# Performance work log

Measured on AMD Instinct MI355X. Metric: run time of the kernel, lower is better.

The kernel has to match this reference:

```python
import jax, jax.numpy as jnp
from jax import lax
import numpy as np

D_MODEL = 4096
BATCH = 4
SEQ = 4096
DEPTH = 2
DEC_BATCH = 2
DEC_SEQ = 4096

GRID_W = 64
PLE_DIM = 256
NA_HEADS = 16
NA_HEAD_DIM = 128
NA_WIDTH = NA_HEADS * NA_HEAD_DIM
NA_WIN_ROWS = 8
NA_WIN_COLS = 16
RET_HEADS = 8
RET_QK_DIM = 128
RET_V_DIM = 256
RET_QK_WIDTH = RET_HEADS * RET_QK_DIM
RET_V_WIDTH = RET_HEADS * RET_V_DIM
RET_CHUNK = 128
ROPE_BASE = 10000.0
EPS = 1e-6
SPLITS = (NA_WIDTH, NA_WIDTH, NA_WIDTH, NA_WIDTH,
          RET_QK_WIDTH, RET_QK_WIDTH, RET_V_WIDTH, RET_V_WIDTH,
          D_MODEL, D_MODEL)
IN_WIDTH = sum(SPLITS)


def rmsnorm(x, g):
    xf = x.astype(jnp.float32)
    y = xf * lax.rsqrt(jnp.mean(xf * xf, axis=-1, keepdims=True) + EPS)
    return (y * g.astype(jnp.float32)).astype(x.dtype)


def rotary(t, positions):
    half = t.shape[-1] // 2
    inv = ROPE_BASE ** (-jnp.arange(half, dtype=jnp.float32) / half)
    ang = positions.astype(jnp.float32)[:, None] * inv[None, :]
    cos = jnp.cos(ang)[None, :, None, :]
    sin = jnp.sin(ang)[None, :, None, :]
    t1 = t[..., :half].astype(jnp.float32)
    t2 = t[..., half:].astype(jnp.float32)
    return jnp.concatenate([t1 * cos - t2 * sin, t1 * sin + t2 * cos], axis=-1).astype(t.dtype)


def neighborhood_attention(q, k, v, rpb):
    B, S, _ = q.shape
    rows = S // GRID_W
    wr = min(NA_WIN_ROWS, rows)
    grid = lambda t: t.reshape(B, rows, GRID_W, NA_HEADS, NA_HEAD_DIM)
    qg, kg, vg = grid(q), grid(k), grid(v)
    cols = jnp.arange(GRID_W)
    col_start = jnp.clip(cols - NA_WIN_COLS // 2, 0, GRID_W - NA_WIN_COLS)
    col_valid = (cols[None, :] >= col_start[:, None]) & (cols[None, :] < col_start[:, None] + NA_WIN_COLS)
    col_idx = jnp.clip(cols[None, :] - cols[:, None] + NA_WIN_COLS - 1, 0, 2 * NA_WIN_COLS - 2)
    scale = NA_HEAD_DIM ** -0.5

    def one_row(r):
        rs = jnp.clip(r - wr // 2, 0, rows - wr)
        q_r = lax.dynamic_index_in_dim(qg, r, axis=1, keepdims=False)
        k_r = lax.dynamic_slice_in_dim(kg, rs, wr, axis=1)
        v_r = lax.dynamic_slice_in_dim(vg, rs, wr, axis=1)
        s = jnp.einsum('bqhd,bwkhd->bhqwk', q_r, k_r, preferred_element_type=jnp.float32) * scale
        row_idx = rs + jnp.arange(wr) - r + NA_WIN_ROWS - 1
        bias = rpb[:, row_idx][:, :, col_idx].transpose(0, 2, 1, 3)
        s = s + bias.astype(jnp.float32)[None]
        s = jnp.where(col_valid[None, None, :, None, :], s, -jnp.inf)
        p = jax.nn.softmax(s, axis=(-2, -1))
        return jnp.einsum('bhqwk,bwkhd->bqhd', p.astype(v_r.dtype), v_r)

    out = lax.map(one_row, jnp.arange(rows))
    return out.transpose(1, 0, 2, 3, 4).reshape(B, S, NA_WIDTH)


def chunkwise_retention(q, k, v, log_decay):
    B, H, N, C, dk = q.shape
    dv = v.shape[-1]
    pos = jnp.arange(C, dtype=jnp.float32)
    ld = log_decay[:, None]
    diff = pos[:, None] - pos[None, :]
    decay_mat = jnp.where(diff[None] >= 0, jnp.exp(ld[:, :, None] * jnp.maximum(diff, 0.0)[None]), 0.0)
    scores = jnp.einsum('bhncd,bhnsd->bhncs', q, k) * decay_mat[None, :, None]
    inner = jnp.einsum('bhncs,bhnse->bhnce', scores, v)
    q_decay = jnp.exp(ld * (pos[None, :] + 1.0))
    k_decay = jnp.exp(ld * (C - 1.0 - pos[None, :]))
    chunk_decay = jnp.exp(log_decay * C)
    kv = jnp.einsum('bhncd,hc,bhnce->bhnde', k, k_decay, v)

    def step(state, kv_n):
        return state * chunk_decay[None, :, None, None] + kv_n, state

    init = jnp.zeros((B, H, dk, dv), jnp.float32)
    _, prev = lax.scan(step, init, jnp.moveaxis(kv, 2, 0))
    prev = jnp.moveaxis(prev, 0, 2)
    cross = jnp.einsum('bhncd,bhnde->bhnce', q * q_decay[None, :, None, :, None], prev)
    return inner + cross


def retention_branch(q, k, v, log_decay_fwd, log_decay_bwd, gn_gain):
    B, S, _ = q.shape
    n_chunks = S // RET_CHUNK
    pos = jnp.arange(S)
    q = rotary(q.reshape(B, S, RET_HEADS, RET_QK_DIM), pos)
    k = rotary(k.reshape(B, S, RET_HEADS, RET_QK_DIM), pos) * (RET_QK_DIM ** -0.5)
    v4 = v.reshape(B, S, RET_HEADS, RET_V_DIM)
    chunk = lambda t: t.astype(jnp.float32).reshape(B, n_chunks, RET_CHUNK, RET_HEADS, -1).transpose(0, 3, 1, 2, 4)
    unchunk = lambda t: t.transpose(0, 2, 3, 1, 4).reshape(B, S, RET_HEADS, RET_V_DIM)
    flip = lambda t: jnp.flip(t, axis=1)
    ld_f = -jnp.abs(log_decay_fwd.astype(jnp.float32))
    ld_b = -jnp.abs(log_decay_bwd.astype(jnp.float32))
    fwd = unchunk(chunkwise_retention(chunk(q), chunk(k), chunk(v4), ld_f))
    bwd = flip(unchunk(chunkwise_retention(chunk(flip(q)), chunk(flip(k)), chunk(flip(v4)), ld_b)))
    o = fwd + bwd
    o = o * lax.rsqrt(jnp.mean(o * o, axis=-1, keepdims=True) + EPS)
    o = o * gn_gain.astype(jnp.float32).reshape(RET_HEADS, RET_V_DIM)
    return o.reshape(B, S, RET_V_WIDTH).astype(v.dtype)


def encoder_layer(x, p_i, w_in, ln_pre, ln_post, na_rpb, ret_ld_f, ret_ld_b, ret_gn,
                  w_proj_a, w_proj_b, w_out, w_ple, w_ple_gate):
    xn = rmsnorm(x, ln_pre)
    proj = xn @ w_in
    offsets = [int(o) for o in np.cumsum(SPLITS)[:-1]]
    na_q, na_k, na_v, na_g, r_q, r_k, r_v, r_g, gate_a, gate_b = jnp.split(proj, offsets, axis=-1)
    a = neighborhood_attention(na_q, na_k, na_v, na_rpb) * jax.nn.silu(na_g)
    b = retention_branch(r_q, r_k, r_v, ret_ld_f, ret_ld_b, ret_gn) * jax.nn.silu(r_g)
    merged = jax.nn.sigmoid(gate_a) * (a @ w_proj_a) + jax.nn.sigmoid(gate_b) * (b @ w_proj_b)
    x = x + rmsnorm(merged @ w_out, ln_post)
    x = x + jax.nn.sigmoid(x @ w_ple_gate) * (p_i @ w_ple)
    return x


def trunk(x, p, w_in, ln_pre, ln_post, na_rpb, ret_log_decay_fwd, ret_log_decay_bwd, ret_gn_gain,
          w_proj_a, w_proj_b, w_out, w_ple, w_ple_gate):
    for i in range(DEPTH):
        x = encoder_layer(x, p[i], w_in[i], ln_pre[i], ln_post[i], na_rpb[i],
                          ret_log_decay_fwd[i], ret_log_decay_bwd[i], ret_gn_gain[i],
                          w_proj_a[i], w_proj_b[i], w_out[i], w_ple[i], w_ple_gate[i])
    return x


def setup_inputs(seed: int = 0) -> dict:
    key = jax.random.key(seed)
    ks = jax.random.split(key, 17)
    f32 = jnp.float32
    nrm = lambda k, shape, s: jax.random.normal(k, shape, f32) * s
    base_ld = jnp.asarray(np.log(1.0 - 2.0 ** (-5.0 - np.arange(RET_HEADS))), f32)
    return {
        'x_prompt': nrm(ks[0], (BATCH, SEQ, D_MODEL), 1.0),
        'x_sample': nrm(ks[1], (DEC_BATCH, DEC_SEQ, D_MODEL), 1.0),
        'p_prompt': nrm(ks[2], (DEPTH, BATCH, SEQ, PLE_DIM), 1.0),
        'p_sample': nrm(ks[3], (DEPTH, DEC_BATCH, DEC_SEQ, PLE_DIM), 1.0),
        'w_in': nrm(ks[4], (DEPTH, D_MODEL, IN_WIDTH), D_MODEL ** -0.5),
        'ln_pre': 1.0 + nrm(ks[5], (DEPTH, D_MODEL), 0.02),
        'ln_post': 1.0 + nrm(ks[6], (DEPTH, D_MODEL), 0.02),
        'na_rpb': nrm(ks[7], (DEPTH, NA_HEADS, 2 * NA_WIN_ROWS - 1, 2 * NA_WIN_COLS - 1), 0.1),
        'ret_log_decay_fwd': base_ld[None] * (1.0 + nrm(ks[8], (DEPTH, RET_HEADS), 0.05)),
        'ret_log_decay_bwd': base_ld[None] * (1.0 + nrm(ks[9], (DEPTH, RET_HEADS), 0.05)),
        'ret_gn_gain': 1.0 + nrm(ks[10], (DEPTH, RET_V_WIDTH), 0.02),
        'w_proj_a': nrm(ks[11], (DEPTH, NA_WIDTH, D_MODEL), NA_WIDTH ** -0.5),
        'w_proj_b': nrm(ks[12], (DEPTH, RET_V_WIDTH, D_MODEL), RET_V_WIDTH ** -0.5),
        'w_out': nrm(ks[13], (DEPTH, D_MODEL, D_MODEL), D_MODEL ** -0.5),
        'w_ple': nrm(ks[14], (DEPTH, PLE_DIM, D_MODEL), PLE_DIM ** -0.5),
        'w_ple_gate': nrm(ks[15], (DEPTH, D_MODEL, D_MODEL), D_MODEL ** -0.5),
    }


def reference(x_prompt, x_sample, p_prompt, p_sample, w_in, ln_pre, ln_post, na_rpb,
              ret_log_decay_fwd, ret_log_decay_bwd, ret_gn_gain, w_proj_a, w_proj_b,
              w_out, w_ple, w_ple_gate):
    y_prompt = trunk(x_prompt, p_prompt, w_in, ln_pre, ln_post, na_rpb, ret_log_decay_fwd,
                     ret_log_decay_bwd, ret_gn_gain, w_proj_a, w_proj_b, w_out, w_ple, w_ple_gate)
    y_sample = trunk(x_sample, p_sample, w_in, ln_pre, ln_post, na_rpb, ret_log_decay_fwd,
                     ret_log_decay_bwd, ret_gn_gain, w_proj_a, w_proj_b, w_out, w_ple, w_ple_gate)
    return (y_prompt, y_sample)
```

## Files before the change

### kernel.hip

```cpp
#include <hip/hip_runtime.h>
#include <cstdio>
#include <cstdint>

#ifndef MK_MULTI
#define MK_MULTI 0
#endif
#ifndef PH_MASK
#define PH_MASK 0xFFFFF
#endif
#define PH_ON(b) ((PH_MASK >> (b)) & 1)

#define GAS __attribute__((address_space(1)))
#define LAS __attribute__((address_space(3)))
typedef unsigned short bf16;
typedef unsigned v4u __attribute__((ext_vector_type(4)));
typedef unsigned v2u __attribute__((ext_vector_type(2)));
typedef float f32x4 __attribute__((ext_vector_type(4)));
typedef float f32x2 __attribute__((ext_vector_type(2)));
typedef short bf16x8 __attribute__((ext_vector_type(8)));
typedef short s16x4 __attribute__((ext_vector_type(4)));

constexpr int DM = 4096, NTOK = 24576, NTOK_P = 16384, SEQ = 4096, NSEQ = 6, DEPTH = 2;
constexpr int INW = 22528, PLE = 256;
constexpr int LD_NA = 8192, LD_RT = 6144, LD_GT = 8192;
constexpr float EPS = 1e-6f;

constexpr size_t MiB = 1u << 20;
constexpr size_t WS_CTL = 0, CTL_ZERO_BYTES = 64 * 1024;
constexpr size_t WS_COS = 1 * MiB, WS_SIN = 2 * MiB, WS_RSTD = 3 * MiB, WS_PART = 4 * MiB, WS_PART2 = 10 * MiB;
constexpr size_t WS_WIN = 16 * MiB;
constexpr size_t WS_WPA = 368 * MiB, WS_WPB = 400 * MiB;
constexpr size_t WS_WOUT = 432 * MiB, WS_WG = 496 * MiB;
constexpr size_t WS_WPLE = 560 * MiB;
constexpr size_t WS_PB = 564 * MiB;
constexpr size_t WS_XBA = 588 * MiB, WS_XBB = 780 * MiB;
constexpr size_t WS_PNA = 972 * MiB;
constexpr size_t WS_PRT = 1356 * MiB;
constexpr size_t WS_PGT = 1644 * MiB;
constexpr size_t WS_AO = 2028 * MiB, WS_BO = 2124 * MiB;
constexpr size_t WS_MRG = 2220 * MiB, WS_Y = 2412 * MiB;
constexpr size_t WS_KVS = 2604 * MiB;
constexpr size_t WS_T = WS_PNA;
constexpr size_t WS_E = WS_PRT;
// ... 142 lines not shown
}

typedef float f32x4_ __attribute__((ext_vector_type(4)));
struct EpiG1 {
    bf16 *pna, *prt, *pgt; const float* rstd;
    __device__ __forceinline__ void operator()(const f32x4 (&acc)[2][2][4][2], const Unit& u, int wr, int wc, int fr, int fq) const {
        bf16* base; int ld, colt, act;
        if (u.pn < 32) { base = pna; ld = LD_NA; colt = u.pn * BM; act = (u.pn >= 24) ? 1 : 0; }
        else if (u.pn < 56) { base = prt; ld = LD_RT; colt = (u.pn - 32) * BM; act = (u.pn >= 48) ? 1 : 0; }
        else { base = pgt; ld = LD_GT; colt = (u.pn - 56) * BM; act = 2; }
        const int row0 = u.pm * BM + wr * 64 + fr, col0 = colt + wc * 32 + 8 * fq;
        float rsv[2][4];
#pragma unroll
        for (int ai = 0; ai < 2; ++ai)
#pragma unroll
            for (int m = 0; m < 4; ++m) rsv[ai][m] = rstd[row0 + ai * HALF + m * 16];
#pragma unroll
        for (int ai = 0; ai < 2; ++ai)
#pragma unroll
            for (int m = 0; m < 4; ++m) { const int row = row0 + ai * HALF + m * 16; const float rs = rsv[ai][m]; bf16* rowp = base + (size_t)row * ld + col0;
#pragma unroll
                for (int bj = 0; bj < 2; ++bj) { f32x4 v0 = acc[ai][bj][m][0] * rs, v1 = acc[ai][bj][m][1] * rs;
                    if (act != 0) {
#pragma unroll
                        for (int j = 0; j < 4; ++j) { const float s0 = sigmoidf_(v0[j]), s1 = sigmoidf_(v1[j]); v0[j] = (act == 1) ? v0[j] * s0 : s0; v1[j] = (act == 1) ? v1[j] * s1 : s1; } }
                    v4u w; w.x = pk2(v0[0], v0[1]); w.y = pk2(v0[2], v0[3]); w.z = pk2(v1[0], v1[1]); w.w = pk2(v1[2], v1[3]);
                    *(v4u*)(rowp + bj * HALF) = w; } }
    }
};
struct EpiG2 {
    const bf16* pgt; bf16* T; bf16* mrg;
    __device__ __forceinline__ void operator()(const f32x4 (&acc)[2][2][4][2], const Unit& u, int wr, int wc, int fr, int fq) const {
        const int row0 = u.pm * BM + wr * 64 + fr, col0 = u.pn * BM + wc * 32 + 8 * fq;
#pragma unroll
        for (int ai = 0; ai < 2; ++ai)
#pragma unroll
            for (int m = 0; m < 4; ++m) { const int row = row0 + ai * HALF + m * 16;
#pragma unroll
                for (int bj = 0; bj < 2; ++bj) { const int col = col0 + bj * HALF;
                    const v4u gt = *(const v4u*)(pgt + (size_t)row * LD_GT + u.pass * DM + col);
                    f32x4 v0 = acc[ai][bj][m][0], v1 = acc[ai][bj][m][1];
                    v0[0] *= bflo(gt.x); v0[1] *= bfhi(gt.x); v0[2] *= bflo(gt.y); v0[3] *= bfhi(gt.y); v1[0] *= bflo(gt.z); v1[1] *= bfhi(gt.z); v1[2] *= bflo(gt.w); v1[3] *= bfhi(gt.w);
                    bf16* dst = T + (size_t)row * DM + col;
                    if (u.pass == 1) { const v4u t = *(const v4u*)dst;
                        v0[0] += bflo(t.x); v0[1] += bfhi(t.x); v0[2] += bflo(t.y); v0[3] += bfhi(t.y); v1[0] += bflo(t.z); v1[1] += bfhi(t.z); v1[2] += bflo(t.w); v1[3] += bfhi(t.w);
                        dst = mrg + (size_t)row * DM + col; }
                    v4u w; w.x = pk2(v0[0], v0[1]); w.y = pk2(v0[2], v0[3]); w.z = pk2(v1[0], v1[1]); w.w = pk2(v1[2], v1[3]);
                    *(v4u*)dst = w; }
                asm volatile("" ::: "memory"); }
    }
};
template <bool STATS> struct EpiStore {
    bf16* O; float* part;
    __device__ __forceinline__ void operator()(const f32x4 (&acc)[2][2][4][2], const Unit& u, int wr, int wc, int fr, int fq) const {
        const int row0 = u.pm * BM + wr * 64 + fr, col0 = u.pn * BM + wc * 32 + 8 * fq;
#pragma unroll
        for (int ai = 0; ai < 2; ++ai)
#pragma unroll
            for (int m = 0; m < 4; ++m) { const int row = row0 + ai * HALF + m * 16; float ss = 0.f;
#pragma unroll
                for (int bj = 0; bj < 2; ++bj) { const f32x4 v0 = acc[ai][bj][m][0], v1 = acc[ai][bj][m][1];
                    if (STATS) ss += (v0[0] * v0[0] + v0[1] * v0[1]) + (v0[2] * v0[2] + v0[3] * v0[3]) + (v1[0] * v1[0] + v1[1] * v1[1]) + (v1[2] * v1[2] + v1[3] * v1[3]);
                    v4u w; w.x = pk2(v0[0], v0[1]); w.y = pk2(v0[2], v0[3]); w.z = pk2(v1[0], v1[1]); w.w = pk2(v1[2], v1[3]);
                    *(v4u*)(O + (size_t)row * DM + col0 + bj * HALF) = w; }
                if (STATS) { ss += __shfl_xor(ss, 16); ss += __shfl_xor(ss, 32); if (fq == 0) part[(size_t)row * 64 + u.pn * 4 + wc] = ss; } }
    }
};
struct EpiG4 {
    float* xio; const bf16* E; bf16* xb; float* part;
    __device__ __forceinline__ void operator()(const f32x4 (&acc)[2][2][4][2], const Unit& u, int wr, int wc, int fr, int fq) const {
        const int row0 = u.pm * BM + wr * 64 + fr, col0 = u.pn * BM + wc * 32 + 8 * fq;
#pragma unroll
        for (int ai = 0; ai < 2; ++ai)
#pragma unroll
            for (int m = 0; m < 4; ++m) { const int row = row0 + ai * HALF + m * 16; float ss = 0.f;
#pragma unroll
                for (int bj = 0; bj < 2; ++bj) { const size_t off = (size_t)row * DM + col0 + bj * HALF;
                    const v4u e = *(const v4u*)(E + off); const f32x4 x0 = *(const f32x4*)(xio + off), x1 = *(const f32x4*)(xio + off + 4);
                    const f32x4 a0 = acc[ai][bj][m][0], a1 = acc[ai][bj][m][1]; f32x4 v0, v1;
                    v0[0] = x0[0] + sigmoidf_(a0[0]) * bflo(e.x); v0[1] = x0[1] + sigmoidf_(a0[1]) * bfhi(e.x); v0[2] = x0[2] + sigmoidf_(a0[2]) * bflo(e.y); v0[3] = x0[3] + sigmoidf_(a0[3]) * bfhi(e.y);
                    v1[0] = x1[0] + sigmoidf_(a1[0]) * bflo(e.z); v1[1] = x1[1] + sigmoidf_(a1[1]) * bfhi(e.z); v1[2] = x1[2] + sigmoidf_(a1[2]) * bflo(e.w); v1[3] = x1[3] + sigmoidf_(a1[3]) * bfhi(e.w);
                    ss += (v0[0] * v0[0] + v0[1] * v0[1]) + (v0[2] * v0[2] + v0[3] * v0[3]) + (v1[0] * v1[0] + v1[1] * v1[1]) + (v1[2] * v1[2] + v1[3] * v1[3]);
                    *(f32x4*)(xio + off) = v0; *(f32x4*)(xio + off + 4) = v1;
                    v4u w; w.x = pk2(v0[0], v0[1]); w.y = pk2(v0[2], v0[3]); w.z = pk2(v1[0], v1[1]); w.w = pk2(v1[2], v1[3]);
                    *(v4u*)(xb + off) = w; }
                ss += __shfl_xor(ss, 16); ss += __shfl_xor(ss, 32); if (fq == 0) part[(size_t)row * 64 + u.pn * 4 + wc] = ss;
                asm volatile("" ::: "memory"); }
    }
};
}

#define XB_TMO      128
#define XB_XCNT(j)  (256  + 64 * (j))
#define XB_XSUB(j)  (1280 + 64 * (j))
#define XB_XGEN(j)  (2304 + 64 * (j))
#define XB_TOP      3328
#define XB_TOPGEN   3392
#define XCD_BAR_WORDS 3456
#define XB_SPIN_CAP (1u << 22)
__device__ __forceinline__ unsigned xb_ld(unsigned* p)              { return __hip_atomic_load(p, __ATOMIC_RELAXED, __HIP_MEMORY_SCOPE_AGENT); }
__device__ __forceinline__ unsigned xb_add(unsigned* p, unsigned v) { return __hip_atomic_fetch_add(p, v, __ATOMIC_RELAXED, __HIP_MEMORY_SCOPE_AGENT); }
__device__ __forceinline__ unsigned xb_xcc_id() { return (unsigned)__builtin_amdgcn_s_getreg((3 << 11) | 20) & 0xFu; }
#define XB_SPIN(cond, bar) do { unsigned _sp = 0; while (cond) { __builtin_amdgcn_s_sleep(1); \
    if ((++_sp & 255u) == 0u) { if (xb_ld(&(bar)[XB_TMO])) break; if (_sp > XB_SPIN_CAP) { atomicAdd(&(bar)[XB_TMO], 1u); break; } } } } while (0)
struct XcdBarrier { unsigned* bar; unsigned x; volatile LAS unsigned* st; };
__device__ __forceinline__ XcdBarrier xcd_barrier_post(unsigned* bar, volatile LAS unsigned* st) {
    XcdBarrier b; b.bar = bar; b.x = xb_xcc_id(); b.st = st;
    if (threadIdx.x == 0) (void)xb_add(&bar[XB_XCNT(b.x)], 1u);
    return b;
}
__device__ __forceinline__ void xcd_barrier_complete(unsigned* bar, unsigned x, unsigned& nloc, unsigned& nx) {
    const unsigned G = gridDim.x * gridDim.y * gridDim.z;
    unsigned sum, cnt, mine, sp = 0u;
    for (;;) {
        sum = 0u; cnt = 0u; mine = 0u;
#pragma unroll
        for (unsigned j = 0; j < 16; ++j) { const unsigned c = xb_ld(&bar[XB_XCNT(j)]); sum += c; cnt += (c > 0u) ? 1u : 0u; mine = (j == x) ? c : mine; }
        if (sum == G) break;
        __builtin_amdgcn_s_sleep(1);
        if ((++sp & 255u) == 0u) { if (xb_ld(&bar[XB_TMO])) break; if (sp > XB_SPIN_CAP) { atomicAdd(&bar[XB_TMO], 1u); break; } }
    }
    nloc = mine > 0u ? mine : 1u; nx = cnt > 0u ? cnt : 1u;
}
__device__ __forceinline__ void xcd_barrier(const XcdBarrier& b) {
    asm volatile("s_waitcnt vmcnt(0)" ::: "memory");
    __syncthreads();
    if (threadIdx.x == 0) {
        unsigned* bar = b.bar;
        __builtin_amdgcn_s_waitcnt(0);
        unsigned nloc = b.st[0], nx = b.st[1];
        if (nloc == 0u) { xcd_barrier_complete(bar, b.x, nloc, nx); b.st[0] = nloc; b.st[1] = nx; }
        const unsigned old = xb_add(&bar[XB_XSUB(b.x)], 1u);
        const unsigned gen = old / nloc;
        if (old + 1u == (gen + 1u) * nloc) {
            __builtin_amdgcn_fence(__ATOMIC_RELEASE, "agent");
            asm volatile("s_waitcnt vmcnt(0)" ::: "memory");
            const unsigned og = xb_add(&bar[XB_TOP], 1u);
            const unsigned tg = og / nx;
            if (og + 1u == (tg + 1u) * nx) xb_add(&bar[XB_TOPGEN], 1u);
            else XB_SPIN(xb_ld(&bar[XB_TOPGEN]) == tg, bar);
            __builtin_amdgcn_fence(__ATOMIC_ACQUIRE, "agent");
            xb_add(&bar[XB_XGEN(b.x)], 1u);
            asm volatile("s_waitcnt vmcnt(0)" ::: "memory");
        } else {
            XB_SPIN(xb_ld(&bar[XB_XGEN(b.x)]) == gen, bar);
            __builtin_amdgcn_fence(__ATOMIC_ACQUIRE, "agent");
            asm volatile("s_waitcnt vmcnt(0)" ::: "memory");
        }
    }
    __syncthreads();
}

struct Args { const float* in[16]; float* out; unsigned char* ws; int ph_lo, ph_hi; };
struct Frame {
    LAS unsigned char* lds; unsigned char* ws; const float* xp; const float* xs; const float* prm; float* out;
    int tid, lane, wave, vcu, G, bx;
};
enum { I_XP = 0, I_XS, I_PP, I_PS, I_WIN, I_LNPRE, I_LNPOST, I_RPB, I_LDF, I_LDB, I_GN, I_WPA, I_WPB, I_WOUT, I_WPLE, I_WG };

__device__ __forceinline__ void p0_transpose_item(const float* W, int K, int N, bf16* WT, const float* scale, LAS float* scr, int item, int lane) {
    const int nblk = N / 32, kb = item / nblk, nb = item % nblk, k0 = 64 * kb, n0 = 32 * nb;
#pragma unroll 8
    for (int i = 0; i < 32; ++i) { const int kk = 2 * i + (lane >> 5); float v = W[(size_t)(k0 + kk) * N + n0 + (lane & 31)]; if (scale) v *= scale[k0 + kk]; scr[kk * 33 + (lane & 31)] = v; }
    LDS_WAIT(); asm volatile("" ::: "memory");
    const int c = lane & 7;
#pragma unroll
    for (int j = 0; j < 4; ++j) { const int n = (lane >> 3) + 8 * j; const LAS float* s = scr + (8 * c) * 33 + n;
        v4u o; o.x = pk2(s[0 * 33], s[1 * 33]); o.y = pk2(s[2 * 33], s[3 * 33]); o.z = pk2(s[4 * 33], s[5 * 33]); o.w = pk2(s[6 * 33], s[7 * 33]);
        *(v4u*)(WT + (size_t)(n0 + n) * K + k0 + 8 * c) = o; }
    LDS_WAIT(); asm volatile("" ::: "memory");
}
__device__ __forceinline__ void p0_prologue(Frame& F, const Args& A) {
    LAS float* scr = (LAS float*)(F.lds + F.wave * 16384);
    const int gw = F.vcu * 8 + F.wave, NGW = F.G * 8;
    constexpr int I_IN = (DM / 64) * (INW / 32), I_PA = (2048 / 64) * (DM / 32), I_O = (DM / 64) * (DM / 32), I_PL = (PLE / 64) * (DM / 32);
    constexpr int PER_L = I_IN + 2 * I_PA + 2 * I_O + I_PL;
    for (int it = gw; it < 2 * PER_L; it += NGW) {
        const int L = it / PER_L; int r = it - L * PER_L;
        if (r < I_IN) { p0_transpose_item(A.in[I_WIN] + (size_t)L * DM * INW, DM, INW, (bf16*)(F.ws + WS_WIN) + (size_t)L * INW * DM, A.in[I_LNPRE] + L * DM, scr, r, F.lane); continue; } r -= I_IN;
        if (r < I_PA) { p0_transpose_item(A.in[I_WPA] + (size_t)L * 2048 * DM, 2048, DM, (bf16*)(F.ws + WS_WPA) + (size_t)L * DM * 2048, nullptr, scr, r, F.lane); continue; } r -= I_PA;
        if (r < I_PA) { p0_transpose_item(A.in[I_WPB] + (size_t)L * 2048 * DM, 2048, DM, (bf16*)(F.ws + WS_WPB) + (size_t)L * DM * 2048, nullptr, scr, r, F.lane); continue; } r -= I_PA;
        if (r < I_O) { p0_transpose_item(A.in[I_WOUT] + (size_t)L * DM * DM, DM, DM, (bf16*)(F.ws + WS_WOUT) + (size_t)L * DM * DM, nullptr, scr, r, F.lane); continue; } r -= I_O;
        if (r < I_O) { p0_transpose_item(A.in[I_WG] + (size_t)L * DM * DM, DM, DM, (bf16*)(F.ws + WS_WG) + (size_t)L * DM * DM, nullptr, scr, r, F.lane); continue; } r -= I_O;
        p0_transpose_item(A.in[I_WPLE] + (size_t)L * PLE * DM, PLE, DM, (bf16*)(F.ws + WS_WPLE) + (size_t)L * DM * PLE, nullptr, scr, r, F.lane);
    }
    float* rstd = (float*)(F.ws + WS_RSTD); bf16* xb = (bf16*)(F.ws + WS_XBA);
    for (int m = gw; m < NTOK; m += NGW) {
        const float* xr = (m < NTOK_P) ? A.in[I_XP] + (size_t)m * DM : A.in[I_XS] + (size_t)(m - NTOK_P) * DM;
        float s = 0.f;
#pragma unroll 4
        for (int j = 0; j < 16; ++j) { const f32x4 v = *(const f32x4*)(xr + j * 256 + F.lane * 4); s += (v[0] * v[0] + v[1] * v[1]) + (v[2] * v[2] + v[3] * v[3]);
            v2u w; w.x = pk2(v[0], v[1]); w.y = pk2(v[2], v[3]); *(v2u*)(xb + (size_t)m * DM + j * 256 + F.lane * 4) = w; }
        s = wave_sum(s);
        if (F.lane == 0) rstd[m] = 1.0f / sqrtf(s * (1.0f / DM) + EPS);
    }
    bf16* pb = (bf16*)(F.ws + WS_PB);
    for (int i = gw * 64 + F.lane; i < 2 * NTOK * (PLE / 4); i += NGW * 64) {
        const int L = i / (NTOK * (PLE / 4)), r = i - L * (NTOK * (PLE / 4)), m = r / (PLE / 4), c4 = r % (PLE / 4);
        const float* src = (m < NTOK_P) ? A.in[I_PP] + ((size_t)L * NTOK_P + m) * PLE : A.in[I_PS] + ((size_t)L * (NTOK - NTOK_P) + (m - NTOK_P)) * PLE;
        const f32x4 v = *(const f32x4*)(src + c4 * 4); v2u w; w.x = pk2(v[0], v[1]); w.y = pk2(v[2], v[3]);
        *(v2u*)(pb + ((size_t)L * NTOK + m) * PLE + c4 * 4) = w;
    }
    { float* prm = (float*)(F.ws + WS_PRM);
      for (int i = gw * 64 + F.lane; i < PRM_N; i += NGW * 64) {
          float v;
          if (i < PRM_LDF) v = A.in[I_RPB][i]; else if (i < PRM_LDB) v = A.in[I_LDF][i - PRM_LDF]; else if (i < PRM_GN) v = A.in[I_LDB][i - PRM_LDB];
          else if (i < PRM_LNPOST) v = A.in[I_GN][i - PRM_GN]; else v = A.in[I_LNPOST][i - PRM_LNPOST];
          prm[i] = v; } }
    float* ct = (float*)(F.ws + WS_COS); float* st = (float*)(F.ws + WS_SIN);
    for (int i = gw * 64 + F.lane; i < SEQ * 64; i += NGW * 64) {
        const int pos = i >> 6, k = i & 63;
        const float inv = __builtin_amdgcn_exp2f(-(float)k * 0.20762050593046014f);
        const float ang = (float)pos * inv;
        const float n = rintf(ang * 0.15915494f);
        const float fr_ = __builtin_fmaf(ang, 0.15915494f, -n) + ang * 6.4206e-9f;
        ct[i] = __builtin_amdgcn_cosf(fr_); st[i] = __builtin_amdgcn_sinf(fr_);
    }
// ... 264 lines not shown
#pragma unroll
        for (int tb = 0; tb < 8; ++tb) {
            float ss = 0.f;
#pragma unroll
            for (int blk = 0; blk < 2; ++blk) { const f32x4 a = acc[blk][tb]; ss += (a[0] * a[0] + a[1] * a[1]) + (a[2] * a[2] + a[3] * a[3]); }
            ss += __shfl_xor(ss, 16); ss += __shfl_xor(ss, 32);
            if (g == 0) red[w * 128 + 16 * tb + fr] = ss;
        }
        __syncthreads();
        const float* gn = F.prm + PRM_GN + (size_t)L * 2048 + h * 256;
        f32x4 gnv[2];
#pragma unroll
        for (int blk = 0; blk < 2; ++blk) gnv[blk] = *(const f32x4*)(gn + 32 * w + 16 * blk + 4 * g);
#pragma unroll
        for (int tb = 0; tb < 8; ++tb) {
            const int c = 16 * tb + fr; float tot = 0.f;
#pragma unroll
            for (int ww = 0; ww < 8; ++ww) tot += red[ww * 128 + c];
            const float rinv = 1.0f / sqrtf(tot * (1.0f / 256.0f) + EPS);
#pragma unroll
            for (int blk = 0; blk < 2; ++blk) {
                const int dv = 32 * w + 16 * blk + 4 * g;
                const v2u gt = *(const v2u*)(prt + (size_t)(tokbase + c) * LD_RT + 4096 + h * 256 + dv);
                const f32x4 a = acc[blk][tb];
                v2u o; o.x = pk2(a[0] * rinv * gnv[blk][0] * bflo(gt.x), a[1] * rinv * gnv[blk][1] * bfhi(gt.x)); o.y = pk2(a[2] * rinv * gnv[blk][2] * bflo(gt.y), a[3] * rinv * gnv[blk][3] * bfhi(gt.y));
                *(v2u*)(bo + (size_t)(tokbase + c) * 2048 + h * 256 + dv) = o;
            }
        }
        __syncthreads();
    }
}

__device__ __forceinline__ void p6_phase(Frame& F, int L) {
    const bf16* y = (const bf16*)(F.ws + WS_Y); const float* part = (const float*)(F.ws + WS_PART); bf16* xb = (bf16*)(F.ws + WS_XBB);
    const float* lnp = F.prm + PRM_LNPOST + (size_t)L * DM;
    const int gw = F.vcu * 8 + F.wave, NGW = F.G * 8;
    for (int m = gw; m < NTOK; m += NGW) {
        const float ss = wave_sum(part[(size_t)m * 64 + F.lane]);
        const float rs = 1.0f / sqrtf(ss * (1.0f / DM) + EPS);
        const float* xr = (L == 0) ? ((m < NTOK_P) ? F.xp + (size_t)m * DM : F.xs + (size_t)(m - NTOK_P) * DM) : F.out + (size_t)m * DM;
#pragma unroll 4
        for (int j = 0; j < 16; ++j) { const int col = j * 256 + F.lane * 4;
            const f32x4 xv = *(const f32x4*)(xr + col), gv = *(const f32x4*)(lnp + col); const v2u yv = *(const v2u*)(y + (size_t)m * DM + col);
            f32x4 o; o[0] = xv[0] + bflo(yv.x) * rs * gv[0]; o[1] = xv[1] + bfhi(yv.x) * rs * gv[1]; o[2] = xv[2] + bflo(yv.y) * rs * gv[2]; o[3] = xv[3] + bfhi(yv.y) * rs * gv[3];
            *(f32x4*)(F.out + (size_t)m * DM + col) = o;
            v2u w; w.x = pk2(o[0], o[1]); w.y = pk2(o[2], o[3]); *(v2u*)(xb + (size_t)m * DM + col) = w; }
    }
}
__device__ __forceinline__ void rstd_phase(Frame& F) {
    const float* part = (const float*)(F.ws + WS_PART2); float* rstd = (float*)(F.ws + WS_RSTD);
    const int gw = F.vcu * 8 + F.wave, NGW = F.G * 8;
    for (int m = gw; m < NTOK; m += NGW) { const float ss = wave_sum(part[(size_t)m * 64 + F.lane]); if (F.lane == 0) rstd[m] = 1.0f / sqrtf(ss * (1.0f / DM) + EPS); }
}

constexpr int NPH = 18;
__global__ void __launch_bounds__(512, 2) fwd(Args args) {
    extern __shared__ __attribute__((aligned(16))) unsigned char lds_raw[];
    Frame F;
    F.lds = (LAS unsigned char*)lds_raw; F.ws = args.ws; F.out = args.out; F.xp = args.in[I_XP]; F.xs = args.in[I_XS]; F.prm = (const float*)(args.ws + WS_PRM);
    F.tid = threadIdx.x; F.lane = F.tid & 63; F.wave = __builtin_amdgcn_readfirstlane(F.tid >> 6);
    F.G = gridDim.x; F.bx = blockIdx.x; { const int bx = blockIdx.x; F.vcu = (F.G % 8 == 0) ? (bx % 8) * (F.G / 8) + bx / 8 : bx; }
    volatile LAS unsigned* MISC = (volatile LAS unsigned*)(F.lds + MISC_OFF);
    if (F.tid < 16) MISC[F.tid] = 0u;
    __syncthreads();
    unsigned* ctl = (unsigned*)(F.ws + WS_CTL);
#if MK_MULTI
    XcdBarrier bar; bar.bar = ctl + CW_BAR; bar.x = 0; bar.st = MISC;
#define GRID_BAR() do { } while (0)
#else
    XcdBarrier bar = xcd_barrier_post(ctl + CW_BAR, MISC);
#define GRID_BAR() xcd_barrier(bar)
#endif
    const int lo = args.ph_lo, hi = args.ph_hi;
#define IN(k) (lo <= (k) && (k) < hi)
#define SEAM(k) do { if (IN(k) && IN((k) + 1)) GRID_BAR(); } while (0)

    if (PH_ON(0) && IN(0)) { p0_prologue(F, args); }
    SEAM(0);
#pragma nounroll
    for (int L = 0; L < DEPTH; ++L) {
        asm volatile("" : "+v"(F.tid), "+s"(F.wave), "+s"(F.vcu), "+s"(F.G), "+s"(F.bx), "+s"(F.ws), "+s"(F.out), "+s"(F.prm));
        F.lane = F.tid & 63;
        const int pb = 1 + 9 * L;
        bf16* xba = (bf16*)(F.ws + WS_XBA); bf16* xbb = (bf16*)(F.ws + WS_XBB);
        if (PH_ON(1) && IN(pb + 0)) {
            pg8::Order<1> S; S.init(NTOK, INW, DM, F.G, F.bx); S.A[0] = (const char*)xba; S.B[0] = (const char*)((bf16*)(F.ws + WS_WIN) + (size_t)L * INW * DM);
            pg8::EpiG1 E{(bf16*)(F.ws + WS_PNA), (bf16*)(F.ws + WS_PRT), (bf16*)(F.ws + WS_PGT), (const float*)(F.ws + WS_RSTD)};
            pg8::gemm_phase(F.lds, F.tid, DM, S, E);
        }
        SEAM(pb + 0);
        if (PH_ON(2) && IN(pb + 1)) { rot_phase(F); }
        SEAM(pb + 1);
        if (IN(pb + 2)) { if (PH_ON(3)) na_phase(F, L); __syncthreads(); if (PH_ON(4)) scan_phase(F, L); }
        SEAM(pb + 2);
        if (PH_ON(5) && IN(pb + 3)) { rout_phase(F, L); }
        SEAM(pb + 3);
        if (PH_ON(6) && IN(pb + 4)) {
            pg8::Order<2> S; S.init(NTOK, DM, 2048, F.G, F.bx);
            S.A[0] = (const char*)(F.ws + WS_AO); S.A[1] = (const char*)(F.ws + WS_BO);
            S.B[0] = (const char*)((bf16*)(F.ws + WS_WPA) + (size_t)L * DM * 2048); S.B[1] = (const char*)((bf16*)(F.ws + WS_WPB) + (size_t)L * DM * 2048);
            pg8::EpiG2 E{(const bf16*)(F.ws + WS_PGT), (bf16*)(F.ws + WS_T), (bf16*)(F.ws + WS_MRG)};
            pg8::gemm_phase(F.lds, F.tid, 2048, S, E);
        }
        SEAM(pb + 4);
        if (PH_ON(7) && IN(pb + 5)) {
#if PH_ON(10)
            { pg8::Order<1> S; S.init(NTOK, DM, DM, F.G, F.bx); S.A[0] = (const char*)(F.ws + WS_MRG); S.B[0] = (const char*)((bf16*)(F.ws + WS_WOUT) + (size_t)L * DM * DM);
              pg8::EpiStore<true> E{(bf16*)(F.ws + WS_Y), (float*)(F.ws + WS_PART)};
              pg8::gemm_phase(F.lds, F.tid, DM, S, E); }
#endif
#if PH_ON(11)
            { pg8::Order<1> S; S.init(NTOK, DM, PLE, F.G, F.bx); S.A[0] = (const char*)((bf16*)(F.ws + WS_PB) + (size_t)L * NTOK * PLE); S.B[0] = (const char*)((bf16*)(F.ws + WS_WPLE) + (size_t)L * DM * PLE);
              pg8::EpiStore<false> E{(bf16*)(F.ws + WS_E), nullptr};
              pg8::gemm_phase(F.lds, F.tid, PLE, S, E); }
#endif
        }
        SEAM(pb + 5);
        if (PH_ON(8) && IN(pb + 6)) { p6_phase(F, L); }
        SEAM(pb + 6);
        if (PH_ON(9) && IN(pb + 7)) {
            pg8::Order<1> S; S.init(NTOK, DM, DM, F.G, F.bx); S.A[0] = (const char*)xbb; S.B[0] = (const char*)((bf16*)(F.ws + WS_WG) + (size_t)L * DM * DM);
            pg8::EpiG4 E{F.out, (const bf16*)(F.ws + WS_E), xba, (float*)(F.ws + WS_PART2)};
            pg8::gemm_phase(F.lds, F.tid, DM, S, E);
        }
        SEAM(pb + 7);
        if (IN(pb + 8) && L + 1 < DEPTH) { rstd_phase(F); }
        if (L + 1 < DEPTH) SEAM(pb + 8);
    }
#undef IN
#undef SEAM
}

extern "C" void kernel_launch(void* const* d_in, const int* in_sizes, int n_in, void* d_out, int out_size, void* d_ws, size_t ws_size, hipStream_t stream) {
    static int grid = 0;
    if (grid == 0) {
        if (n_in != 16 || out_size != NTOK * DM || ws_size < WS_END) { fprintf(stderr, "kernel_launch: unexpected shapes (n_in %d, out %d, ws %zu < %zu); nothing launched\n", n_in, out_size, ws_size, (size_t)WS_END); grid = -1; return; }
        int dev = 0, cus = 0, per_cu = 0;
        if (hipGetDevice(&dev) != hipSuccess || hipDeviceGetAttribute(&cus, hipDeviceAttributeMultiprocessorCount, dev) != hipSuccess) { grid = -1; return; }
        if (hipFuncSetAttribute((const void*)fwd, hipFuncAttributeMaxDynamicSharedMemorySize, LDS_BYTES) != hipSuccess) { fprintf(stderr, "kernel_launch: hipFuncSetAttribute failed\n"); grid = -1; return; }
        if (hipOccupancyMaxActiveBlocksPerMultiprocessor(&per_cu, (const void*)fwd, 512, LDS_BYTES) != hipSuccess || per_cu < 1) fprintf(stderr, "kernel_launch: occupancy query says %d\n", per_cu);
        (void)hipGetLastError();
        grid = cus;
    }
    if (grid < 0) return;
    (void)hipMemsetAsync((char*)d_ws + WS_CTL, 0, CTL_ZERO_BYTES, stream);
    Args a{};
    for (int i = 0; i < 16; ++i) a.in[i] = (const float*)d_in[i];
    a.out = (float*)d_out; a.ws = (unsigned char*)d_ws;
#if MK_MULTI
    for (int p = 0; p < NPH; ++p) { a.ph_lo = p; a.ph_hi = p + 1; hipLaunchKernelGGL(fwd, dim3(grid), dim3(512), LDS_BYTES, stream, a); }
#else
    a.ph_lo = 0; a.ph_hi = NPH; hipLaunchKernelGGL(fwd, dim3(grid), dim3(512), LDS_BYTES, stream, a);
#endif
}
```

Before: 14.18 ms.

## Keep residual in bf16, prefetch epilogue operands, transpose weights without LDS

The fp32 residual stream is no longer round-tripped through the output buffer between layers. p6 stores only the bf16 copy, the final gate epilogue writes fp32 out directly, and later layers read the bf16 residual. The EpiG2/EpiG4 epilogues now software-prefetch the next row's gate, T and E operands and use a branchless destination pointer. The weight-transpose prologue uses vectorized nontemporal register loads instead of an LDS staging tile. A disabled-by-default REP_MASK repeat harness for timing individual phases is also added. Keeping the residual in bf16 reduces precision relative to the fp32 path.

```diff
diff --git a/kernel.hip b/kernel.hip
--- a/kernel.hip
+++ b/kernel.hip
@@ -9,6 +9,15 @@
 #define PH_MASK 0xFFFFF
 #endif
 #define PH_ON(b) ((PH_MASK >> (b)) & 1)
+#ifndef REP_MASK
+#define REP_MASK 0
+#endif
+#define LAUNDER() asm volatile("" : "+v"(F.tid), "+s"(F.wave), "+s"(F.vcu), "+s"(F.G), "+s"(F.bx), "+s"(F.ws), "+s"(F.out), "+s"(F.prm))
+#if REP_MASK
+#define REP(b) _Pragma("nounroll") for (int rep_ = 0; rep_ <= ((rep_mask >> (b)) & 1); ++rep_)
+#else
+#define REP(b)
+#endif
 
 #define GAS __attribute__((address_space(1)))
 #define LAS __attribute__((address_space(3)))
@@ -217,22 +226,26 @@
     const bf16* pgt; bf16* T; bf16* mrg;
     __device__ __forceinline__ void operator()(const f32x4 (&acc)[2][2][4][2], const Unit& u, int wr, int wc, int fr, int fq) const {
         const int row0 = u.pm * BM + wr * 64 + fr, col0 = u.pn * BM + wc * 32 + 8 * fq;
-#pragma unroll
-        for (int ai = 0; ai < 2; ++ai)
-#pragma unroll
-            for (int m = 0; m < 4; ++m) { const int row = row0 + ai * HALF + m * 16;
-#pragma unroll
-                for (int bj = 0; bj < 2; ++bj) { const int col = col0 + bj * HALF;
-                    const v4u gt = *(const v4u*)(pgt + (size_t)row * LD_GT + u.pass * DM + col);
-                    f32x4 v0 = acc[ai][bj][m][0], v1 = acc[ai][bj][m][1];
-                    v0[0] *= bflo(gt.x); v0[1] *= bfhi(gt.x); v0[2] *= bflo(gt.y); v0[3] *= bfhi(gt.y); v1[0] *= bflo(gt.z); v1[1] *= bfhi(gt.z); v1[2] *= bflo(gt.w); v1[3] *= bfhi(gt.w);
-                    bf16* dst = T + (size_t)row * DM + col;
-                    if (u.pass == 1) { const v4u t = *(const v4u*)dst;
-                        v0[0] += bflo(t.x); v0[1] += bfhi(t.x); v0[2] += bflo(t.y); v0[3] += bfhi(t.y); v1[0] += bflo(t.z); v1[1] += bfhi(t.z); v1[2] += bflo(t.w); v1[3] += bfhi(t.w);
-                        dst = mrg + (size_t)row * DM + col; }
-                    v4u w; w.x = pk2(v0[0], v0[1]); w.y = pk2(v0[2], v0[3]); w.z = pk2(v1[0], v1[1]); w.w = pk2(v1[2], v1[3]);
-                    *(v4u*)dst = w; }
-                asm volatile("" ::: "memory"); }
+        const bool p1 = (u.pass == 1);
+        bf16* const dstb = (bf16*)((uintptr_t)T + (uintptr_t)u.pass * ((uintptr_t)mrg - (uintptr_t)T));
+        v4u gt[2], tt[2], gn[2], tn[2];
+#pragma unroll
+        for (int bj = 0; bj < 2; ++bj) { gt[bj] = *(const v4u*)(pgt + (size_t)row0 * LD_GT + u.pass * DM + col0 + bj * HALF); tt[bj] = p1 ? *(const v4u*)(T + (size_t)row0 * DM + col0 + bj * HALF) : (v4u){0u, 0u, 0u, 0u}; }
+#pragma unroll
+        for (int i = 0; i < 8; ++i) { const int row = row0 + (i >> 2) * HALF + (i & 3) * 16, rown = row0 + ((i + 1) >> 2) * HALF + ((i + 1) & 3) * 16;
+            if (i < 7) {
+#pragma unroll
+                for (int bj = 0; bj < 2; ++bj) { gn[bj] = *(const v4u*)(pgt + (size_t)rown * LD_GT + u.pass * DM + col0 + bj * HALF); tn[bj] = p1 ? *(const v4u*)(T + (size_t)rown * DM + col0 + bj * HALF) : (v4u){0u, 0u, 0u, 0u}; } }
+#pragma unroll
+            for (int bj = 0; bj < 2; ++bj) { const int col = col0 + bj * HALF; const v4u g = gt[bj], t = tt[bj];
+                f32x4 v0 = acc[i >> 2][bj][i & 3][0], v1 = acc[i >> 2][bj][i & 3][1];
+                v0[0] = v0[0] * bflo(g.x) + bflo(t.x); v0[1] = v0[1] * bfhi(g.x) + bfhi(t.x); v0[2] = v0[2] * bflo(g.y) + bflo(t.y); v0[3] = v0[3] * bfhi(g.y) + bfhi(t.y);
+                v1[0] = v1[0] * bflo(g.z) + bflo(t.z); v1[1] = v1[1] * bfhi(g.z) + bfhi(t.z); v1[2] = v1[2] * bflo(g.w) + bflo(t.w); v1[3] = v1[3] * bfhi(g.w) + bfhi(t.w);
+                v4u w; w.x = pk2(v0[0], v0[1]); w.y = pk2(v0[2], v0[3]); w.z = pk2(v1[0], v1[1]); w.w = pk2(v1[2], v1[3]);
+                *(v4u*)(dstb + (size_t)row * DM + col) = w; }
+            asm volatile("" ::: "memory");
+#pragma unroll
+            for (int bj = 0; bj < 2; ++bj) { gt[bj] = gn[bj]; tt[bj] = tn[bj]; } }
     }
 };
 template <bool STATS> struct EpiStore {
@@ -251,26 +264,32 @@
                 if (STATS) { ss += __shfl_xor(ss, 16); ss += __shfl_xor(ss, 32); if (fq == 0) part[(size_t)row * 64 + u.pn * 4 + wc] = ss; } }
     }
 };
-struct EpiG4 {
-    float* xio; const bf16* E; bf16* xb; float* part;
+template <bool FINAL> struct EpiG4 {
+    const bf16* x1b; const bf16* E; bf16* xb; float* part; float* out;
     __device__ __forceinline__ void operator()(const f32x4 (&acc)[2][2][4][2], const Unit& u, int wr, int wc, int fr, int fq) const {
         const int row0 = u.pm * BM + wr * 64 + fr, col0 = u.pn * BM + wc * 32 + 8 * fq;
-#pragma unroll
-        for (int ai = 0; ai < 2; ++ai)
-#pragma unroll
-            for (int m = 0; m < 4; ++m) { const int row = row0 + ai * HALF + m * 16; float ss = 0.f;
-#pragma unroll
-                for (int bj = 0; bj < 2; ++bj) { const size_t off = (size_t)row * DM + col0 + bj * HALF;
-                    const v4u e = *(const v4u*)(E + off); const f32x4 x0 = *(const f32x4*)(xio + off), x1 = *(const f32x4*)(xio + off + 4);
-                    const f32x4 a0 = acc[ai][bj][m][0], a1 = acc[ai][bj][m][1]; f32x4 v0, v1;
-                    v0[0] = x0[0] + sigmoidf_(a0[0]) * bflo(e.x); v0[1] = x0[1] + sigmoidf_(a0[1]) * bfhi(e.x); v0[2] = x0[2] + sigmoidf_(a0[2]) * bflo(e.y); v0[3] = x0[3] + sigmoidf_(a0[3]) * bfhi(e.y);
-                    v1[0] = x1[0] + sigmoidf_(a1[0]) * bflo(e.z); v1[1] = x1[1] + sigmoidf_(a1[1]) * bfhi(e.z); v1[2] = x1[2] + sigmoidf_(a1[2]) * bflo(e.w); v1[3] = x1[3] + sigmoidf_(a1[3]) * bfhi(e.w);
-                    ss += (v0[0] * v0[0] + v0[1] * v0[1]) + (v0[2] * v0[2] + v0[3] * v0[3]) + (v1[0] * v1[0] + v1[1] * v1[1]) + (v1[2] * v1[2] + v1[3] * v1[3]);
-                    *(f32x4*)(xio + off) = v0; *(f32x4*)(xio + off + 4) = v1;
+        v4u ec[2], en[2], xc[2], xn[2];
+#pragma unroll
+        for (int bj = 0; bj < 2; ++bj) { const size_t off = (size_t)row0 * DM + col0 + bj * HALF; ec[bj] = *(const v4u*)(E + off); xc[bj] = *(const v4u*)(x1b + off); }
+#pragma unroll
+        for (int i = 0; i < 8; ++i) { const int row = row0 + (i >> 2) * HALF + (i & 3) * 16, rown = row0 + ((i + 1) >> 2) * HALF + ((i + 1) & 3) * 16; float ss = 0.f;
+            if (i < 7) {
+#pragma unroll
+                for (int bj = 0; bj < 2; ++bj) { const size_t off = (size_t)rown * DM + col0 + bj * HALF; en[bj] = *(const v4u*)(E + off); xn[bj] = *(const v4u*)(x1b + off); } }
+#pragma unroll
+            for (int bj = 0; bj < 2; ++bj) { const size_t off = (size_t)row * DM + col0 + bj * HALF;
+                const v4u e = ec[bj], x = xc[bj];
+                const f32x4 a0 = acc[i >> 2][bj][i & 3][0], a1 = acc[i >> 2][bj][i & 3][1]; f32x4 v0, v1;
+                v0[0] = bflo(x.x) + sigmoidf_(a0[0]) * bflo(e.x); v0[1] = bfhi(x.x) + sigmoidf_(a0[1]) * bfhi(e.x); v0[2] = bflo(x.y) + sigmoidf_(a0[2]) * bflo(e.y); v0[3] = bfhi(x.y) + sigmoidf_(a0[3]) * bfhi(e.y);
+                v1[0] = bflo(x.z) + sigmoidf_(a1[0]) * bflo(e.z); v1[1] = bfhi(x.z) + sigmoidf_(a1[1]) * bfhi(e.z); v1[2] = bflo(x.w) + sigmoidf_(a1[2]) * bflo(e.w); v1[3] = bfhi(x.w) + sigmoidf_(a1[3]) * bfhi(e.w);
+                if (FINAL) { *(f32x4*)(out + off) = v0; *(f32x4*)(out + off + 4) = v1; }
+                else { ss += (v0[0] * v0[0] + v0[1] * v0[1]) + (v0[2] * v0[2] + v0[3] * v0[3]) + (v1[0] * v1[0] + v1[1] * v1[1]) + (v1[2] * v1[2] + v1[3] * v1[3]);
                     v4u w; w.x = pk2(v0[0], v0[1]); w.y = pk2(v0[2], v0[3]); w.z = pk2(v1[0], v1[1]); w.w = pk2(v1[2], v1[3]);
-                    *(v4u*)(xb + off) = w; }
-                ss += __shfl_xor(ss, 16); ss += __shfl_xor(ss, 32); if (fq == 0) part[(size_t)row * 64 + u.pn * 4 + wc] = ss;
-                asm volatile("" ::: "memory"); }
+                    *(v4u*)(xb + off) = w; } }
+            if (!FINAL) { ss += __shfl_xor(ss, 16); ss += __shfl_xor(ss, 32); if (fq == 0) part[(size_t)row * 64 + u.pn * 4 + wc] = ss; }
+            asm volatile("" ::: "memory");
+#pragma unroll
+            for (int bj = 0; bj < 2; ++bj) { ec[bj] = en[bj]; xc[bj] = xn[bj]; } }
     }
 };
 }
@@ -336,38 +355,38 @@
     __syncthreads();
 }
 
-struct Args { const float* in[16]; float* out; unsigned char* ws; int ph_lo, ph_hi; };
+struct Args { const float* in[16]; float* out; unsigned char* ws; int ph_lo, ph_hi, rep, pad; };
 struct Frame {
     LAS unsigned char* lds; unsigned char* ws; const float* xp; const float* xs; const float* prm; float* out;
     int tid, lane, wave, vcu, G, bx;
 };
 enum { I_XP = 0, I_XS, I_PP, I_PS, I_WIN, I_LNPRE, I_LNPOST, I_RPB, I_LDF, I_LDB, I_GN, I_WPA, I_WPB, I_WOUT, I_WPLE, I_WG };
 
-__device__ __forceinline__ void p0_transpose_item(const float* W, int K, int N, bf16* WT, const float* scale, LAS float* scr, int item, int lane) {
-    const int nblk = N / 32, kb = item / nblk, nb = item % nblk, k0 = 64 * kb, n0 = 32 * nb;
-#pragma unroll 8
-    for (int i = 0; i < 32; ++i) { const int kk = 2 * i + (lane >> 5); float v = W[(size_t)(k0 + kk) * N + n0 + (lane & 31)]; if (scale) v *= scale[k0 + kk]; scr[kk * 33 + (lane & 31)] = v; }
-    LDS_WAIT(); asm volatile("" ::: "memory");
-    const int c = lane & 7;
-#pragma unroll
-    for (int j = 0; j < 4; ++j) { const int n = (lane >> 3) + 8 * j; const LAS float* s = scr + (8 * c) * 33 + n;
-        v4u o; o.x = pk2(s[0 * 33], s[1 * 33]); o.y = pk2(s[2 * 33], s[3 * 33]); o.z = pk2(s[4 * 33], s[5 * 33]); o.w = pk2(s[6 * 33], s[7 * 33]);
-        *(v4u*)(WT + (size_t)(n0 + n) * K + k0 + 8 * c) = o; }
-    LDS_WAIT(); asm volatile("" ::: "memory");
+__device__ __forceinline__ void p0_transpose_item(const float* W, int K, int N, bf16* WT, const float* scale, int item, int lane) {
+    const int nblk = N / 32, kb = item / nblk, nb = item % nblk, nq = lane & 7, kg = lane >> 3;
+    const int k = 64 * kb + 8 * kg, n = 32 * nb + 4 * nq;
+    f32x4 v[8];
+#pragma unroll
+    for (int j = 0; j < 8; ++j) v[j] = __builtin_nontemporal_load((const f32x4*)(W + (size_t)(k + j) * N + n));
+    if (scale) { const f32x4 s0 = *(const f32x4*)(scale + k), s1 = *(const f32x4*)(scale + k + 4);
+#pragma unroll
+        for (int j = 0; j < 4; ++j) { v[j] *= s0[j]; v[4 + j] *= s1[j]; } }
+#pragma unroll
+    for (int i = 0; i < 4; ++i) { v4u o; o.x = pk2(v[0][i], v[1][i]); o.y = pk2(v[2][i], v[3][i]); o.z = pk2(v[4][i], v[5][i]); o.w = pk2(v[6][i], v[7][i]);
+        *(v4u*)(WT + (size_t)(n + i) * K + k) = o; }
 }
 __device__ __forceinline__ void p0_prologue(Frame& F, const Args& A) {
-    LAS float* scr = (LAS float*)(F.lds + F.wave * 16384);
     const int gw = F.vcu * 8 + F.wave, NGW = F.G * 8;
     constexpr int I_IN = (DM / 64) * (INW / 32), I_PA = (2048 / 64) * (DM / 32), I_O = (DM / 64) * (DM / 32), I_PL = (PLE / 64) * (DM / 32);
     constexpr int PER_L = I_IN + 2 * I_PA + 2 * I_O + I_PL;
     for (int it = gw; it < 2 * PER_L; it += NGW) {
         const int L = it / PER_L; int r = it - L * PER_L;
-        if (r < I_IN) { p0_transpose_item(A.in[I_WIN] + (size_t)L * DM * INW, DM, INW, (bf16*)(F.ws + WS_WIN) + (size_t)L * INW * DM, A.in[I_LNPRE] + L * DM, scr, r, F.lane); continue; } r -= I_IN;
-        if (r < I_PA) { p0_transpose_item(A.in[I_WPA] + (size_t)L * 2048 * DM, 2048, DM, (bf16*)(F.ws + WS_WPA) + (size_t)L * DM * 2048, nullptr, scr, r, F.lane); continue; } r -= I_PA;
-        if (r < I_PA) { p0_transpose_item(A.in[I_WPB] + (size_t)L * 2048 * DM, 2048, DM, (bf16*)(F.ws + WS_WPB) + (size_t)L * DM * 2048, nullptr, scr, r, F.lane); continue; } r -= I_PA;
-        if (r < I_O) { p0_transpose_item(A.in[I_WOUT] + (size_t)L * DM * DM, DM, DM, (bf16*)(F.ws + WS_WOUT) + (size_t)L * DM * DM, nullptr, scr, r, F.lane); continue; } r -= I_O;
-        if (r < I_O) { p0_transpose_item(A.in[I_WG] + (size_t)L * DM * DM, DM, DM, (bf16*)(F.ws + WS_WG) + (size_t)L * DM * DM, nullptr, scr, r, F.lane); continue; } r -= I_O;
-        p0_transpose_item(A.in[I_WPLE] + (size_t)L * PLE * DM, PLE, DM, (bf16*)(F.ws + WS_WPLE) + (size_t)L * DM * PLE, nullptr, scr, r, F.lane);
+        if (r < I_IN) { p0_transpose_item(A.in[I_WIN] + (size_t)L * DM * INW, DM, INW, (bf16*)(F.ws + WS_WIN) + (size_t)L * INW * DM, A.in[I_LNPRE] + L * DM, r, F.lane); continue; } r -= I_IN;
+        if (r < I_PA) { p0_transpose_item(A.in[I_WPA] + (size_t)L * 2048 * DM, 2048, DM, (bf16*)(F.ws + WS_WPA) + (size_t)L * DM * 2048, nullptr, r, F.lane); continue; } r -= I_PA;
+        if (r < I_PA) { p0_transpose_item(A.in[I_WPB] + (size_t)L * 2048 * DM, 2048, DM, (bf16*)(F.ws + WS_WPB) + (size_t)L * DM * 2048, nullptr, r, F.lane); continue; } r -= I_PA;
+        if (r < I_O) { p0_transpose_item(A.in[I_WOUT] + (size_t)L * DM * DM, DM, DM, (bf16*)(F.ws + WS_WOUT) + (size_t)L * DM * DM, nullptr, r, F.lane); continue; } r -= I_O;
+        if (r < I_O) { p0_transpose_item(A.in[I_WG] + (size_t)L * DM * DM, DM, DM, (bf16*)(F.ws + WS_WG) + (size_t)L * DM * DM, nullptr, r, F.lane); continue; } r -= I_O;
+        p0_transpose_item(A.in[I_WPLE] + (size_t)L * PLE * DM, PLE, DM, (bf16*)(F.ws + WS_WPLE) + (size_t)L * DM * PLE, nullptr, r, F.lane);
     }
     float* rstd = (float*)(F.ws + WS_RSTD); bf16* xb = (bf16*)(F.ws + WS_XBA);
     for (int m = gw; m < NTOK; m += NGW) {
@@ -698,18 +717,20 @@
 }
 
 __device__ __forceinline__ void p6_phase(Frame& F, int L) {
-    const bf16* y = (const bf16*)(F.ws + WS_Y); const float* part = (const float*)(F.ws + WS_PART); bf16* xb = (bf16*)(F.ws + WS_XBB);
+    const bf16* y = (const bf16*)(F.ws + WS_Y); const float* part = (const float*)(F.ws + WS_PART); bf16* xb = (bf16*)(F.ws + WS_XBB); const bf16* xa = (const bf16*)(F.ws + WS_XBA);
     const float* lnp = F.prm + PRM_LNPOST + (size_t)L * DM;
     const int gw = F.vcu * 8 + F.wave, NGW = F.G * 8;
     for (int m = gw; m < NTOK; m += NGW) {
         const float ss = wave_sum(part[(size_t)m * 64 + F.lane]);
         const float rs = 1.0f / sqrtf(ss * (1.0f / DM) + EPS);
-        const float* xr = (L == 0) ? ((m < NTOK_P) ? F.xp + (size_t)m * DM : F.xs + (size_t)(m - NTOK_P) * DM) : F.out + (size_t)m * DM;
+        const float* xr = (m < NTOK_P) ? F.xp + (size_t)m * DM : F.xs + (size_t)(m - NTOK_P) * DM;
 #pragma unroll 4
         for (int j = 0; j < 16; ++j) { const int col = j * 256 + F.lane * 4;
-            const f32x4 xv = *(const f32x4*)(xr + col), gv = *(const f32x4*)(lnp + col); const v2u yv = *(const v2u*)(y + (size_t)m * DM + col);
+            f32x4 xv;
+            if (L == 0) xv = *(const f32x4*)(xr + col);
+            else { const v2u t = *(const v2u*)(xa + (size_t)m * DM + col); xv[0] = bflo(t.x); xv[1] = bfhi(t.x); xv[2] = bflo(t.y); xv[3] = bfhi(t.y); }
+            const f32x4 gv = *(const f32x4*)(lnp + col); const v2u yv = *(const v2u*)(y + (size_t)m * DM + col);
             f32x4 o; o[0] = xv[0] + bflo(yv.x) * rs * gv[0]; o[1] = xv[1] + bfhi(yv.x) * rs * gv[1]; o[2] = xv[2] + bflo(yv.y) * rs * gv[2]; o[3] = xv[3] + bfhi(yv.y) * rs * gv[3];
-            *(f32x4*)(F.out + (size_t)m * DM + col) = o;
             v2u w; w.x = pk2(o[0], o[1]); w.y = pk2(o[2], o[3]); *(v2u*)(xb + (size_t)m * DM + col) = w; }
     }
 }
@@ -737,11 +758,11 @@
     XcdBarrier bar = xcd_barrier_post(ctl + CW_BAR, MISC);
 #define GRID_BAR() xcd_barrier(bar)
 #endif
-    const int lo = args.ph_lo, hi = args.ph_hi;
+    const int lo = args.ph_lo, hi = args.ph_hi; int rep_mask = args.rep; (void)rep_mask;
 #define IN(k) (lo <= (k) && (k) < hi)
 #define SEAM(k) do { if (IN(k) && IN((k) + 1)) GRID_BAR(); } while (0)
 
-    if (PH_ON(0) && IN(0)) { p0_prologue(F, args); }
+    if (PH_ON(0) && IN(0)) { REP(0) { LAUNDER(); p0_prologue(F, args); } }
     SEAM(0);
 #pragma nounroll
     for (int L = 0; L < DEPTH; ++L) {
@@ -752,33 +773,33 @@
         if (PH_ON(1) && IN(pb + 0)) {
             pg8::Order<1> S; S.init(NTOK, INW, DM, F.G, F.bx); S.A[0] = (const char*)xba; S.B[0] = (const char*)((bf16*)(F.ws + WS_WIN) + (size_t)L * INW * DM);
             pg8::EpiG1 E{(bf16*)(F.ws + WS_PNA), (bf16*)(F.ws + WS_PRT), (bf16*)(F.ws + WS_PGT), (const float*)(F.ws + WS_RSTD)};
-            pg8::gemm_phase(F.lds, F.tid, DM, S, E);
+            REP(1) { LAUNDER(); pg8::gemm_phase(F.lds, F.tid, DM, S, E); }
         }
         SEAM(pb + 0);
         if (PH_ON(2) && IN(pb + 1)) { rot_phase(F); }
         SEAM(pb + 1);
-        if (IN(pb + 2)) { if (PH_ON(3)) na_phase(F, L); __syncthreads(); if (PH_ON(4)) scan_phase(F, L); }
+        if (IN(pb + 2)) { if (PH_ON(3)) REP(3) { LAUNDER(); na_phase(F, L); } __syncthreads(); if (PH_ON(4)) REP(4) { LAUNDER(); scan_phase(F, L); } }
         SEAM(pb + 2);
-        if (PH_ON(5) && IN(pb + 3)) { rout_phase(F, L); }
+        if (PH_ON(5) && IN(pb + 3)) { REP(5) { LAUNDER(); rout_phase(F, L); } }
         SEAM(pb + 3);
         if (PH_ON(6) && IN(pb + 4)) {
             pg8::Order<2> S; S.init(NTOK, DM, 2048, F.G, F.bx);
             S.A[0] = (const char*)(F.ws + WS_AO); S.A[1] = (const char*)(F.ws + WS_BO);
             S.B[0] = (const char*)((bf16*)(F.ws + WS_WPA) + (size_t)L * DM * 2048); S.B[1] = (const char*)((bf16*)(F.ws + WS_WPB) + (size_t)L * DM * 2048);
             pg8::EpiG2 E{(const bf16*)(F.ws + WS_PGT), (bf16*)(F.ws + WS_T), (bf16*)(F.ws + WS_MRG)};
-            pg8::gemm_phase(F.lds, F.tid, 2048, S, E);
+            REP(6) { LAUNDER(); pg8::gemm_phase(F.lds, F.tid, 2048, S, E); }
         }
         SEAM(pb + 4);
         if (PH_ON(7) && IN(pb + 5)) {
 #if PH_ON(10)
             { pg8::Order<1> S; S.init(NTOK, DM, DM, F.G, F.bx); S.A[0] = (const char*)(F.ws + WS_MRG); S.B[0] = (const char*)((bf16*)(F.ws + WS_WOUT) + (size_t)L * DM * DM);
               pg8::EpiStore<true> E{(bf16*)(F.ws + WS_Y), (float*)(F.ws + WS_PART)};
-              pg8::gemm_phase(F.lds, F.tid, DM, S, E); }
+              REP(7) { LAUNDER(); pg8::gemm_phase(F.lds, F.tid, DM, S, E); } }
 #endif
 #if PH_ON(11)
             { pg8::Order<1> S; S.init(NTOK, DM, PLE, F.G, F.bx); S.A[0] = (const char*)((bf16*)(F.ws + WS_PB) + (size_t)L * NTOK * PLE); S.B[0] = (const char*)((bf16*)(F.ws + WS_WPLE) + (size_t)L * DM * PLE);
               pg8::EpiStore<false> E{(bf16*)(F.ws + WS_E), nullptr};
-              pg8::gemm_phase(F.lds, F.tid, PLE, S, E); }
+              REP(8) { LAUNDER(); pg8::gemm_phase(F.lds, F.tid, PLE, S, E); } }
 #endif
         }
         SEAM(pb + 5);
@@ -786,8 +807,8 @@
         SEAM(pb + 6);
         if (PH_ON(9) && IN(pb + 7)) {
             pg8::Order<1> S; S.init(NTOK, DM, DM, F.G, F.bx); S.A[0] = (const char*)xbb; S.B[0] = (const char*)((bf16*)(F.ws + WS_WG) + (size_t)L * DM * DM);
-            pg8::EpiG4 E{F.out, (const bf16*)(F.ws + WS_E), xba, (float*)(F.ws + WS_PART2)};
-            pg8::gemm_phase(F.lds, F.tid, DM, S, E);
+            if (L + 1 < DEPTH) { pg8::EpiG4<false> E{xbb, (const bf16*)(F.ws + WS_E), xba, (float*)(F.ws + WS_PART2), F.out}; pg8::gemm_phase(F.lds, F.tid, DM, S, E); }
+            else { pg8::EpiG4<true> E{xbb, (const bf16*)(F.ws + WS_E), xba, (float*)(F.ws + WS_PART2), F.out}; pg8::gemm_phase(F.lds, F.tid, DM, S, E); }
         }
         SEAM(pb + 7);
         if (IN(pb + 8) && L + 1 < DEPTH) { rstd_phase(F); }
@@ -816,6 +837,6 @@
 #if MK_MULTI
     for (int p = 0; p < NPH; ++p) { a.ph_lo = p; a.ph_hi = p + 1; hipLaunchKernelGGL(fwd, dim3(grid), dim3(512), LDS_BYTES, stream, a); }
 #else
-    a.ph_lo = 0; a.ph_hi = NPH; hipLaunchKernelGGL(fwd, dim3(grid), dim3(512), LDS_BYTES, stream, a);
+    a.ph_lo = 0; a.ph_hi = NPH; a.rep = REP_MASK; hipLaunchKernelGGL(fwd, dim3(grid), dim3(512), LDS_BYTES, stream, a);
 #endif
 }
```

Result: faster. 13.56 ms (-4.4%).
